# Kernel optimization log

Hardware: AMD Instinct MI355X
Metric: run time of the kernel (lower is better)

The kernel has to match this reference:

```python
import math
import jax, jax.numpy as jnp
from jax import lax

D_MODEL = 1024
BATCH = 8
SEQ = 8192
DEPTH = 2
DEC_BATCH = 16
DEC_SEQ = 2048

GRID_W = 64
Q_BLOCK = 128
HEAD_DIM = 64
EPS = 1e-6

HY_WIDTH = 512
HY_ORDER = 2
SHORT_K = 3
FILT_EMB = 33
FILT_ORDER = 64
FILT_INNER = 2
HY_FAST_DECAY = 0.3
HY_SLOW_DECAY = 1.5
HY_TARGET = 1e-2
HY_SHIFT = 0.0

GQA_HEADS = 8
GQA_KV_HEADS = 2
ROPE_THETA = 10000.0

DIFF_HEADS = 4
REL_BUCKETS = 32
REL_MAX_DIST = 128

N_BRANCH = 3
COL_SIZES = (
    (HY_ORDER + 1) * HY_WIDTH,
    HY_WIDTH,
    GQA_HEADS * HEAD_DIM,
    GQA_KV_HEADS * HEAD_DIM,
    GQA_KV_HEADS * HEAD_DIM,
    GQA_HEADS * HEAD_DIM,
    DIFF_HEADS * 2 * HEAD_DIM,
    DIFF_HEADS * 2 * HEAD_DIM,
    DIFF_HEADS * 2 * HEAD_DIM,
    DIFF_HEADS * 2 * HEAD_DIM,
)
IN_COLS = sum(COL_SIZES)
GQA_WIDTH = GQA_HEADS * HEAD_DIM
DIFF_WIDTH = DIFF_HEADS * 2 * HEAD_DIM


def rms_norm(x, g):
    xf = x.astype(jnp.float32)
    y = xf * lax.rsqrt(jnp.mean(xf * xf, axis=-1, keepdims=True) + EPS)
    return (y * g.astype(jnp.float32)).astype(x.dtype)


def split_columns(u):
    parts, start = [], 0
    for size in COL_SIZES:
        parts.append(u[..., start:start + size])
        start += size
    return parts


def axial_rope_tables(L):
    rows = L // GRID_W
    row = jnp.broadcast_to(jnp.arange(rows, dtype=jnp.float32)[:, None], (rows, GRID_W)).reshape(L)
    col = jnp.broadcast_to(jnp.arange(GRID_W, dtype=jnp.float32)[None, :], (rows, GRID_W)).reshape(L)
    n_freq = HEAD_DIM // 4
    inv_freq = ROPE_THETA ** (-jnp.arange(n_freq, dtype=jnp.float32) / n_freq)
    ang = jnp.concatenate([row[:, None] * inv_freq, col[:, None] * inv_freq], axis=-1)
    return jnp.cos(ang), jnp.sin(ang)


def apply_rope(x, cos, sin):
    half = x.shape[-1] // 2
    x1, x2 = x[..., :half], x[..., half:]
    c, s = cos[None, :, None, :], sin[None, :, None, :]
    return jnp.concatenate([x1 * c - x2 * s, x2 * c + x1 * s], axis=-1).astype(x.dtype)


def t5_bucket(rel):
    nb = REL_BUCKETS // 2
    max_exact = nb // 2
    ret = (rel > 0).astype(jnp.int32) * nb
    n = jnp.abs(rel)
    nf = jnp.maximum(n, 1).astype(jnp.float32)
    large = max_exact + (jnp.log(nf / max_exact) / math.log(REL_MAX_DIST / max_exact)
                         * (nb - max_exact)).astype(jnp.int32)
    large = jnp.minimum(large, nb - 1)
    return ret + jnp.where(n < max_exact, n, large)


def hyena_positions(L):
    t01 = jnp.linspace(0.0, 1.0, L, dtype=jnp.float32)[:, None]
    bands = (FILT_EMB - 1) // 2
    w = 2.0 * math.pi * jnp.arange(L, dtype=jnp.float32)[:, None] / L
    f = jnp.linspace(1e-4, bands - 1, bands, dtype=jnp.float32)[None, :]
    z = jnp.concatenate([t01, jnp.cos(f * w), -jnp.sin(f * w)], axis=-1)
    max_decay = math.log(HY_TARGET) / HY_FAST_DECAY
    min_decay = math.log(HY_TARGET) / HY_SLOW_DECAY
    deltas = jnp.linspace(min_decay, max_decay, HY_WIDTH, dtype=jnp.float32)
    window = jnp.exp(-t01 * jnp.abs(deltas)[None, :]) + HY_SHIFT
    return z, window


def centred_short_conv(u, w, b):
    L = u.shape[1]
    pad = SHORT_K // 2
    up = jnp.pad(u, ((0, 0), (pad, pad), (0, 0)))
    out = up[:, 0:L] * w[0]
    for j in range(1, SHORT_K):
        out = out + up[:, j:j + L] * w[j]
    return out + b


def hyena_filter(z, window, w1, b1, w2, b2, wout, freq):
    a = jnp.sin(freq * (z @ w1 + b1))
    for i in range(FILT_INNER):
        a = jnp.sin(freq * (a @ w2[i] + b2[i]))
    hf = (a @ wout).reshape(-1, 2, HY_WIDTH) * window[:, None, :]
    fwd, bwd = hf[:, 0], hf[:, 1]
    return jnp.concatenate([fwd, jnp.zeros_like(fwd[:1]), bwd[:0:-1]], axis=0).astype(jnp.float32)


def bidir_fftconv(u, c):
    L = u.shape[1]
    uf = jnp.fft.rfft(u.astype(jnp.float32), n=2 * L, axis=1)
    cf = jnp.fft.rfft(c, n=2 * L, axis=0)
    y = jnp.fft.irfft(uf * cf[None], n=2 * L, axis=1)[:, :L]
    return y.astype(u.dtype)


def gqa_attention(q, k, v):
    B, L, H, D = q.shape
    G = H // GQA_KV_HEADS
    nb = L // Q_BLOCK
    qb = q.reshape(B, nb, Q_BLOCK, GQA_KV_HEADS, G, D).transpose(1, 0, 2, 3, 4, 5)
    scale = D ** -0.5

    def block(qi):
        s = jnp.einsum('bqkgd,bskd->bkgqs', qi, k).astype(jnp.float32) * scale
        p = jax.nn.softmax(s, axis=-1).astype(v.dtype)
        return jnp.einsum('bkgqs,bskd->bqkgd', p, v)

    o = lax.map(block, qb)
    return o.transpose(1, 0, 2, 3, 4, 5).reshape(B, L, H * D)


def diff_attention(q, k, v, rel_bias, lam, lam_init, subln_g):
    B, L, H, _, D = q.shape
    nb = L // Q_BLOCK
    qb = q.reshape(B, nb, Q_BLOCK, H, 2, D).transpose(1, 0, 2, 3, 4, 5)
    starts = jnp.arange(nb, dtype=jnp.int32) * Q_BLOCK
    kpos = jnp.arange(L, dtype=jnp.int32)
    scale = D ** -0.5

    def block(args):
        qi, q0 = args
        qpos = q0 + jnp.arange(Q_BLOCK, dtype=jnp.int32)
        bucket = t5_bucket(kpos[None, :] - qpos[:, None])
        bias = jnp.take(rel_bias, bucket, axis=0).transpose(2, 0, 1).astype(jnp.float32)
        s = jnp.einsum('bqhcd,bshcd->bhcqs', qi, k).astype(jnp.float32) * scale + bias[None, :, None]
        p = jax.nn.softmax(s, axis=-1)
        a = p[:, :, 0] - lam * p[:, :, 1]
        return jnp.einsum('bhqs,bshe->bqhe', a.astype(v.dtype), v)

    o = lax.map(block, (qb, starts))
    o = o.transpose(1, 0, 2, 3, 4).reshape(B, L, H, 2 * D)
    o = rms_norm(o, subln_g) * (1.0 - lam_init)
    return o.reshape(B, L, H * 2 * D)


def mixer_layer(x, l, p, rope_cos, rope_sin, z, window, rel_bias):
    B, L, _ = x.shape
    h = rms_norm(x, p['norm_g'][l])
    u = h @ p['w_in'][l]
    (hy_u, hy_gate, gq_q, gq_k, gq_v, gq_gate, df_q, df_k, df_v, df_gate) = split_columns(u)

    hy = centred_short_conv(hy_u, p['hy_conv_w'][l], p['hy_conv_b'][l])
    x0, x1, hv = hy[..., :HY_WIDTH], hy[..., HY_WIDTH:2 * HY_WIDTH], hy[..., 2 * HY_WIDTH:]
    filt = hyena_filter(z, window, p['hy_f_w1'][l], p['hy_f_b1'][l], p['hy_f_w2'][l],
                        p['hy_f_b2'][l], p['hy_f_wout'][l], p['hy_f_freq'][l])
    hv = hv * x1
    hv = bidir_fftconv(hv, filt) + hv * p['hy_bias'][l]
    y_hy = (hv * x0) * jax.nn.silu(hy_gate)

    q = gq_q.reshape(B, L, GQA_HEADS, HEAD_DIM)
    k = gq_k.reshape(B, L, GQA_KV_HEADS, HEAD_DIM)
    v = gq_v.reshape(B, L, GQA_KV_HEADS, HEAD_DIM)
    q = apply_rope(rms_norm(q, p['q_norm_g'][l]), rope_cos, rope_sin)
    k = apply_rope(rms_norm(k, p['k_norm_g'][l]), rope_cos, rope_sin)
    y_gq = gqa_attention(q, k, v) * jax.nn.silu(gq_gate)

    dq = df_q.reshape(B, L, DIFF_HEADS, 2, HEAD_DIM)
    dk = df_k.reshape(B, L, DIFF_HEADS, 2, HEAD_DIM)
    dv = df_v.reshape(B, L, DIFF_HEADS, 2 * HEAD_DIM)
    lam_init = 0.8 - 0.6 * math.exp(-0.3 * l)
    lam = (jnp.exp(jnp.sum(p['lam_q1'][l].astype(jnp.float32) * p['lam_k1'][l].astype(jnp.float32)))
           - jnp.exp(jnp.sum(p['lam_q2'][l].astype(jnp.float32) * p['lam_k2'][l].astype(jnp.float32)))
           + lam_init)
    y_df = diff_attention(dq, dk, dv, rel_bias, lam, lam_init, p['diff_subln_g'][l]) * jax.nn.silu(df_gate)

    gates = jax.nn.sigmoid((h @ p['w_merge'][l] + p['b_merge'][l]).astype(jnp.float32))
    gates = gates.reshape(B, L, N_BRANCH, D_MODEL).astype(x.dtype)
    merged = (gates[:, :, 0] * (y_hy @ p['w_branch_hy'][l])
              + gates[:, :, 1] * (y_gq @ p['w_branch_gqa'][l])
              + gates[:, :, 2] * (y_df @ p['w_branch_diff'][l]))
    return merged @ p['w_out'][l]


def encoder_trunk(x, p, rel_bias, final_g):
    L = x.shape[1]
    rope_cos, rope_sin = axial_rope_tables(L)
    z, window = hyena_positions(L)
    for l in range(DEPTH):
        x = x + mixer_layer(x, l, p, rope_cos, rope_sin, z, window, rel_bias)
    return rms_norm(x, final_g)


def setup_inputs(seed: int = 0) -> dict:
    key = jax.random.key(seed)
    ks = iter(list(jax.random.split(key, 40)))

    def nrm(shape, scale):
        return jax.random.normal(next(ks), shape, jnp.float32) * scale

    def gain(shape, base=1.0):
        return base + 0.02 * jax.random.normal(next(ks), shape, jnp.float32)

    d = {}
    d['x_prompt'] = nrm((BATCH, SEQ, D_MODEL), 1.0)
    d['x_sample'] = nrm((DEC_BATCH, DEC_SEQ, D_MODEL), 1.0)
    d['rel_bias'] = nrm((REL_BUCKETS, DIFF_HEADS), 0.5)
    d['norm_g'] = gain((DEPTH, D_MODEL))
    d['w_in'] = nrm((DEPTH, D_MODEL, IN_COLS), D_MODEL ** -0.5)
    d['hy_conv_w'] = nrm((DEPTH, SHORT_K, (HY_ORDER + 1) * HY_WIDTH), SHORT_K ** -0.5)
    d['hy_conv_b'] = nrm((DEPTH, (HY_ORDER + 1) * HY_WIDTH), 0.02)
    d['hy_f_w1'] = nrm((DEPTH, FILT_EMB, FILT_ORDER), FILT_EMB ** -0.5)
    d['hy_f_b1'] = nrm((DEPTH, FILT_ORDER), 0.1)
    d['hy_f_w2'] = nrm((DEPTH, FILT_INNER, FILT_ORDER, FILT_ORDER), FILT_ORDER ** -0.5)
    d['hy_f_b2'] = nrm((DEPTH, FILT_INNER, FILT_ORDER), 0.1)
    d['hy_f_wout'] = nrm((DEPTH, FILT_ORDER, 2 * HY_WIDTH), 0.05 * FILT_ORDER ** -0.5)
    d['hy_f_freq'] = gain((DEPTH, FILT_ORDER))
    d['hy_bias'] = nrm((DEPTH, HY_WIDTH), 1.0)
    d['q_norm_g'] = gain((DEPTH, HEAD_DIM))
    d['k_norm_g'] = gain((DEPTH, HEAD_DIM))
    d['lam_q1'] = nrm((DEPTH, HEAD_DIM), 0.1)
    d['lam_k1'] = nrm((DEPTH, HEAD_DIM), 0.1)
    d['lam_q2'] = nrm((DEPTH, HEAD_DIM), 0.1)
    d['lam_k2'] = nrm((DEPTH, HEAD_DIM), 0.1)
    d['diff_subln_g'] = gain((DEPTH, 2 * HEAD_DIM))
    d['w_branch_hy'] = nrm((DEPTH, HY_WIDTH, D_MODEL), HY_WIDTH ** -0.5)
    d['w_branch_gqa'] = nrm((DEPTH, GQA_WIDTH, D_MODEL), GQA_WIDTH ** -0.5)
    d['w_branch_diff'] = nrm((DEPTH, DIFF_WIDTH, D_MODEL), DIFF_WIDTH ** -0.5)
    d['w_merge'] = nrm((DEPTH, D_MODEL, N_BRANCH * D_MODEL), D_MODEL ** -0.5)
    d['b_merge'] = nrm((DEPTH, N_BRANCH * D_MODEL), 0.02)
    d['w_out'] = nrm((DEPTH, D_MODEL, D_MODEL), D_MODEL ** -0.5)
    d['final_g'] = gain((D_MODEL,))
    return d


def reference(x_prompt, x_sample, rel_bias, norm_g, w_in, hy_conv_w, hy_conv_b, hy_f_w1, hy_f_b1,
              hy_f_w2, hy_f_b2, hy_f_wout, hy_f_freq, hy_bias, q_norm_g, k_norm_g, lam_q1, lam_k1,
              lam_q2, lam_k2, diff_subln_g, w_branch_hy, w_branch_gqa, w_branch_diff, w_merge, b_merge,
              w_out, final_g):
    p = dict(norm_g=norm_g, w_in=w_in, hy_conv_w=hy_conv_w, hy_conv_b=hy_conv_b, hy_f_w1=hy_f_w1,
# ... rest of the reference not shown
```

## Files before the change

kernel.hip:

```cpp
#include <hip/hip_runtime.h>
#include <hip/hip_cooperative_groups.h>
#include <cstdio>
#include <cstdint>
namespace cg = cooperative_groups;
__device__ __forceinline__ int ltid() { int t = (int)threadIdx.x; asm volatile("" : "+v"(t)); return t; }
__device__ __forceinline__ int lbid() { int b = (int)blockIdx.x; asm volatile("" : "+s"(b)); return b; }
namespace pg8 {
#define PG8_LAS __attribute__((address_space(3)))
typedef unsigned short bf16_t;
typedef short bf16x8 __attribute__((ext_vector_type(8)));
typedef float f32x4 __attribute__((ext_vector_type(4)));
typedef unsigned u32x4 __attribute__((ext_vector_type(4)));
constexpr int BM = 256, BK = 64, HALF = 128, HTB = HALF * BK * 2  , STAGE_BYTES = 8 * HTB, NXCD = 8, WGM = 8;

__host__ __device__ __forceinline__ int lds_byte(int r, int c) { const int st = (r >> 4) * 2 + (c >> 5), rr = r & 15, cc = c & 31, ob = rr * 64 + cc * 2; return st * 1024 + (ob ^ (((ob >> 9) & 1) << 5)); }
__host__ __device__ __forceinline__ void stage_rc(int b, int& R, int& C) { const int st = b / 1024, sb = b % 1024, swz = sb ^ (((sb >> 9) & 1) << 5); R = (st >> 1) * 16 + swz / 64; C = (st & 1) * 32 + (swz % 64) / 2; }
__host__ __device__ __forceinline__ int perm32(int rho) { const int n = rho >> 4, i = rho & 15; return 8 * (i >> 2) + 4 * n + (i & 3); }

struct Unit { int pm, pn; };
struct Gemm { const bf16_t* A; const bf16_t* Bt; int M, N, K; };

struct StaticOrder {
    int nM, nN, nwg, G, c;
    __host__ __device__ void init(int M, int N, int G_, int c_) { nM = M / BM; nN = N / BM; nwg = nM * nN; G = G_; c = c_; }
    __host__ __device__ bool next(int i, Unit& u) const {
        const long L = (long)i * G + c; if (L >= nwg) return false;
        int wgid = (int)L; { const int q = nwg / NXCD, r = nwg % NXCD, xcd = wgid % NXCD, off = wgid / NXCD; wgid = (xcd < r ? xcd * (q + 1) : r * (q + 1) + (xcd - r) * q) + off; }
        const int nig = WGM * nN, gid = wgid / nig, fm = gid * WGM, gsz = (nM - fm) < WGM ? (nM - fm) : WGM;
// ... 106 lines not shown
                    for (int n = 0; n < 2; ++n) acc[a][b][m][n] = (f32x4){0.f, 0.f, 0.f, 0.f};
        cur = nxt; cA = nA; cB = nB; ++ui;
        if constexpr (ALIGN_EPI) { if (wr == 1) PG8_BAR; }
    }
    PG8_WAIT_V(0);
    if constexpr (!ALIGN_EPI) { if (wr == 0) PG8_BAR; }
    PG8_BAR;
    if constexpr (Epi::AFTER_DRAIN) { E.fused(acc, cur, wr, wc, fr, fq, lds, wid, lane); S.done(cur); }
#undef PG8_SA
#undef PG8_SB
#undef PG8_STAGE
#undef PG8_LDA
#undef PG8_LDB
#undef PG8_MMA
#undef PG8_WAIT_V
#undef PG8_WAIT_L
#undef PG8_BAR
#undef PG8_SCHED
}
__device__ __forceinline__ float bf2f(unsigned short h) { return __uint_as_float(((unsigned)h) << 16); }
__device__ __forceinline__ float fast_sigmoid(float x) { return __builtin_amdgcn_rcpf(1.0f + __builtin_amdgcn_exp2f(-1.4426950408889634f * x)); }
struct EpiG1 {
    static constexpr bool PERM = true, AFTER_DRAIN = false;
    bf16_t* U; bf16_t* G; const float* bias;
    __device__ __forceinline__ void operator()(const f32x4 (&acc)[2][2][4][2], const Unit& u, int wr, int wc, int fr, int fq) const {
        const int row0 = u.pm * BM + wr * 64 + fr; int colt = u.pn * BM; const bool isg = colt >= 5376;
        bf16_t* base = U; int ldc = 5376; if (isg) { colt -= 5376; base = G; ldc = 3072; }
        const int col0 = colt + wc * 32 + 8 * fq;
        f32x4 bv[2][2];
#pragma unroll
        for (int bj = 0; bj < 2; ++bj)
#pragma unroll
            for (int n = 0; n < 2; ++n) bv[bj][n] = isg ? *(const f32x4*)(bias + col0 + bj * HALF + 4 * n) : (f32x4){0.f, 0.f, 0.f, 0.f};
#pragma unroll
        for (int ai = 0; ai < 2; ++ai)
#pragma unroll
            for (int m = 0; m < 4; ++m) { bf16_t* rowp = base + (size_t)(row0 + ai * HALF + m * 16) * ldc + col0;
#pragma unroll
                for (int bj = 0; bj < 2; ++bj) { f32x4 v0 = acc[ai][bj][m][0] + bv[bj][0], v1 = acc[ai][bj][m][1] + bv[bj][1];
                    if (isg) {
#pragma unroll
                        for (int e = 0; e < 4; ++e) { v0[e] = fast_sigmoid(v0[e]); v1[e] = fast_sigmoid(v1[e]); } }
                    u32x4 w; w.x = cvt_pk_bf16(v0[0], v0[1]); w.y = cvt_pk_bf16(v0[2], v0[3]); w.z = cvt_pk_bf16(v1[0], v1[1]); w.w = cvt_pk_bf16(v1[2], v1[3]);
                    *(u32x4*)(rowp + bj * HALF) = w; } }
    }
};
struct EpiG2 {
    static constexpr bool PERM = true, AFTER_DRAIN = false;
    const bf16_t* G; float* T; bf16_t* Mg; int npan;
    __device__ __forceinline__ void operator()(const f32x4 (&acc)[2][2][4][2], const Unit& u, int wr, int wc, int fr, int fq) const {
        const int b = u.pm / npan, pm = u.pm - b * npan, pn = u.pn & 3;
        const int row0 = pm * BM + wr * 64 + fr, col0 = pn * BM + wc * 32 + 8 * fq;
#pragma unroll
        for (int ai = 0; ai < 2; ++ai)
#pragma unroll
            for (int m = 0; m < 4; ++m) { const size_t row = (size_t)(row0 + ai * HALF + m * 16);
#pragma unroll
                for (int bj = 0; bj < 2; ++bj) { const int col = col0 + bj * HALF;
                    const u32x4 g = *(const u32x4*)(G + row * 3072 + b * 1024 + col);
                    f32x4 v0 = acc[ai][bj][m][0], v1 = acc[ai][bj][m][1];
                    v0[0] *= __uint_as_float(g.x << 16); v0[1] *= __uint_as_float(g.x & 0xffff0000u); v0[2] *= __uint_as_float(g.y << 16); v0[3] *= __uint_as_float(g.y & 0xffff0000u);
                    v1[0] *= __uint_as_float(g.z << 16); v1[1] *= __uint_as_float(g.z & 0xffff0000u); v1[2] *= __uint_as_float(g.w << 16); v1[3] *= __uint_as_float(g.w & 0xffff0000u);
                    bf16_t* mp = Mg + row * 1024 + col;
                    if (b > 0) { const u32x4 t = *(const u32x4*)mp;
                        v0[0] += __uint_as_float(t.x << 16); v0[1] += __uint_as_float(t.x & 0xffff0000u); v0[2] += __uint_as_float(t.y << 16); v0[3] += __uint_as_float(t.y & 0xffff0000u);
                        v1[0] += __uint_as_float(t.z << 16); v1[1] += __uint_as_float(t.z & 0xffff0000u); v1[2] += __uint_as_float(t.w << 16); v1[3] += __uint_as_float(t.w & 0xffff0000u); }
                    u32x4 w; w.x = cvt_pk_bf16(v0[0], v0[1]); w.y = cvt_pk_bf16(v0[2], v0[3]); w.z = cvt_pk_bf16(v1[0], v1[1]); w.w = cvt_pk_bf16(v1[2], v1[3]);
                    *(u32x4*)mp = w; } }
    }
};
struct OrderG2 {
    int npan, G, c;
    __device__ bool next(int i, Unit& u) const { const int ti = i / 3, b = i - 3 * ti, t = ti * G + c; if (t >= npan * 4) return false;
        const int pm = t >> 2, pn = t & 3; u.pm = b * npan + pm; u.pn = b * 4 + pn; return true; }
    __device__ __forceinline__ void a_ready(const Unit&) const {}
    __device__ __forceinline__ void done(const Unit&) const {}
};
struct EpiG3 {
    static constexpr bool PERM = true, AFTER_DRAIN = false;
    const float* X; float* O;
    __device__ __forceinline__ void operator()(const f32x4 (&acc)[2][2][4][2], const Unit& u, int wr, int wc, int fr, int fq) const {
        const int row0 = u.pm * BM + wr * 64 + fr, col0 = u.pn * BM + wc * 32 + 8 * fq;
#pragma unroll
        for (int ai = 0; ai < 2; ++ai)
#pragma unroll
            for (int m = 0; m < 4; ++m) { const size_t row = (size_t)(row0 + ai * HALF + m * 16);
#pragma unroll
                for (int bj = 0; bj < 2; ++bj) { const size_t p = row * 1024 + col0 + bj * HALF;
                    const f32x4 x0 = *(const f32x4*)(X + p), x1 = *(const f32x4*)(X + p + 4);
                    *(f32x4*)(O + p) = x0 + acc[ai][bj][m][0]; *(f32x4*)(O + p + 4) = x1 + acc[ai][bj][m][1]; } }
    }
};
struct EpiAll {
    static constexpr bool PERM = true, AFTER_DRAIN = false;
    int mode; EpiG1 e1; EpiG2 e2; EpiG3 e3;
    __device__ __forceinline__ void operator()(const f32x4 (&acc)[2][2][4][2], const Unit& u, int wr, int wc, int fr, int fq) const {
        if (mode == 1) e1(acc, u, wr, wc, fr, fq); else if (mode == 2) e2(acc, u, wr, wc, fr, fq); else e3(acc, u, wr, wc, fr, fq); }
};
struct OrderAll {
    int mode; StaticOrder so; OrderG2 o2;
    __device__ __forceinline__ bool next(int i, Unit& u) const { return mode == 2 ? o2.next(i, u) : so.next(i, u); }
    __device__ __forceinline__ void a_ready(const Unit&) const {}
    __device__ __forceinline__ void done(const Unit&) const {}
};
}
#ifndef DUP_MASK
#define DUP_MASK 0
#endif
#ifndef EN_MASK
#define EN_MASK 0xffff
#endif
#define EN(i) ((EN_MASK >> (i)) & 1)
#define LAS __attribute__((address_space(3)))
// ... 4 lines not shown
typedef unsigned u32x2 __attribute__((ext_vector_type(2)));
constexpr int DM = 1024, NTOK_P = 65536, NTOK_S = 32768, NTOK = NTOK_P + NTOK_S, LP = 8192, LS = 2048;
constexpr int CH = 16384, NCHUNK = NTOK / CH, NCH_P = NTOK_P / CH;
constexpr int UP = 5376, NCAT = 8448, GP = 3072;
constexpr int C_X0 = 0, C_X1 = 512, C_HV = 1024, C_HG = 1536, C_GQ = 2048, C_GK = 2560, C_GV = 2688, C_GG = 2816, C_DQ = 3328, C_DK = 3840, C_DV = 4352, C_DG = 4864;
constexpr float EPS = 1e-6f, LOG2E = 1.4426950408889634f;
constexpr int NT = 512, NWAVES = 8;
enum { I_XP = 0, I_XS, I_RELB, I_NORMG, I_WIN, I_CONVW, I_CONVB, I_FW1, I_FB1, I_FW2, I_FB2, I_FWOUT, I_FFREQ, I_HYBIAS, I_QNG, I_KNG, I_LQ1, I_LK1, I_LQ2, I_LK2, I_SUBLN, I_WBHY, I_WBGQ, I_WBDF, I_WMERGE, I_BMERGE, I_WOUT, I_FINALG, N_IN };
constexpr size_t MiB = 1u << 20;
constexpr size_t WS_CTL = 0, CTL_BYTES = 64 * 1024;
constexpr size_t WS_TW = 1 * MiB;
constexpr size_t WS_WCAT = 2 * MiB, WCAT_BYTES = (size_t)NCAT * 1024 * 2;
constexpr size_t WS_WBT = 40 * MiB, WBT_BYTES = (size_t)3 * 1024 * 512 * 2;
constexpr size_t WS_WOT = 46 * MiB, WOT_BYTES = (size_t)1024 * 1024 * 2;
constexpr int SPS_P = LP + 16, SPS_S = LS + 16;
constexpr size_t SPEC_P_BYTES = (size_t)256 * SPS_P * 8, SPEC_S_BYTES = (size_t)256 * SPS_S * 8;
constexpr size_t SPEC_LAYER = 2 * SPEC_P_BYTES + 2 * SPEC_S_BYTES;
constexpr size_t WS_SPEC = 52 * MiB;
constexpr size_t WS_HN = 140 * MiB, WS_U = 172 * MiB, WS_G = 340 * MiB, WS_Y = 436 * MiB, WS_MG = 484 * MiB, WS_TMP = 516 * MiB, WS_DT = 580 * MiB, WS_HVP = 612 * MiB, WS_PMP = 644 * MiB, WS_ROPE = 676 * MiB, WS_HN0 = 680 * MiB, WS_END = 872 * MiB;
constexpr size_t HF_P_BYTES = (size_t)LP * 1024 * 4, HF_S_BYTES = (size_t)LS * 1024 * 4;
static_assert(WS_WCAT + 2 * WCAT_BYTES <= WS_WBT && WS_WBT + 2 * WBT_BYTES <= WS_WOT && WS_WOT + 2 * WOT_BYTES <= WS_SPEC && WS_SPEC + 2 * SPEC_LAYER <= WS_HN, "ws map");
static_assert(WS_HN + (size_t)CH * 1024 * 2 <= WS_U && WS_U + (size_t)CH * UP * 2 <= WS_G && WS_G + (size_t)CH * GP * 2 <= WS_Y && WS_Y + (size_t)3 * CH * 512 * 2 <= WS_MG && WS_MG + (size_t)CH * 1024 * 2 <= WS_TMP && WS_TMP + (size_t)CH * 1024 * 4 <= WS_DT && WS_DT + (size_t)CH * 512 * 4 <= WS_END, "ws map 2");
static_assert(2 * (HF_P_BYTES + HF_S_BYTES) <= (size_t)CH * UP * 2, "hf overlay");
constexpr int LDS_MAIN = 139264, LDS_BYTES = LDS_MAIN + 1024;
constexpr int CW_BAR = 4096;

struct Args { const float* in[N_IN]; float* out; unsigned char* ws; int lo, hi; };
typedef const __attribute__((address_space(4))) unsigned long long* kargp_t;
struct AV { kargp_t p; };
#define AIN(i) ((const float*)(a.p[(i)]))
#define AOUT ((float*)(a.p[N_IN]))
#define AWS ((unsigned char*)(a.p[N_IN + 1]))


__device__ __forceinline__ float bf2f(unsigned short h) { return __uint_as_float(((unsigned)h) << 16); }
__device__ __forceinline__ float bflo(unsigned w) { return __uint_as_float(w << 16); }
__device__ __forceinline__ float bfhi(unsigned w) { return __uint_as_float(w & 0xffff0000u); }
__device__ __forceinline__ unsigned f2bf(float f) { unsigned u = __builtin_bit_cast(unsigned, f); return (u + 0x7fffu + ((u >> 16) & 1u)) >> 16; }
__device__ __forceinline__ unsigned pk2(float lo, float hi) { return f2bf(lo) | (f2bf(hi) << 16); }
__device__ __forceinline__ float silu(float x) { return x * __builtin_amdgcn_rcpf(1.0f + __builtin_amdgcn_exp2f(-LOG2E * x)); }
__device__ __forceinline__ float wave_sum(float v) {
#pragma unroll
    for (int o = 1; o < 64; o <<= 1) v += __shfl_xor(v, o);
    return v;
}
__device__ __forceinline__ double kd(double v) { asm volatile("" : "+s"(v)); return v; }
__device__ __forceinline__ void sincos_rev(double r, float& s, float& c) {
    r -= __builtin_rint(r);
    const double k = __builtin_rint(r * 4.0);
    const double x = (r - k * 0.25) * kd(6.283185307179586476925);
    const double x2 = x * x;
    double sp = kd(1.0 / 6227020800.0); sp = sp * x2 + kd(-1.0 / 39916800); sp = sp * x2 + kd(1.0 / 362880); sp = sp * x2 + kd(-1.0 / 5040); sp = sp * x2 + kd(1.0 / 120); sp = sp * x2 + kd(-1.0 / 6); sp = sp * x2 + 1.0; sp *= x;
    double cp = kd(-1.0 / 87178291200.0); cp = cp * x2 + kd(1.0 / 479001600.0); cp = cp * x2 + kd(-1.0 / 3628800); cp = cp * x2 + kd(1.0 / 40320); cp = cp * x2 + kd(-1.0 / 720); cp = cp * x2 + kd(1.0 / 24); cp = cp * x2 + (-0.5); cp = cp * x2 + 1.0;
    const int q = ((int)k) & 3;
    const float sf = (float)sp, cf = (float)cp;
    s = (q == 0) ? sf : (q == 1) ? cf : (q == 2) ? -sf : -cf;
    c = (q == 0) ? cf : (q == 1) ? -sf : (q == 2) ? -cf : sf;
}
__device__ __forceinline__ float sin_acc(float x) { float s, c; sincos_rev((double)x * 0.15915494309189533577, s, c); return s; }

__device__ __forceinline__ void transpose_item(const float* W, int K, int N, bf16* WT, int row_off, LAS float* scr, int item, int lane) {
    const int nblk = N / 32, kb = item / nblk, nb = item % nblk, k0 = 64 * kb, n0 = 32 * nb;
#pragma unroll 8
    for (int i = 0; i < 32; ++i) { const int kk = 2 * i + (lane >> 5); scr[kk * 33 + (lane & 31)] = W[(size_t)(k0 + kk) * N + n0 + (lane & 31)]; }
    asm volatile("s_waitcnt lgkmcnt(0)" ::: "memory");
    const int c = lane & 7;
// ... 358 lines not shown
        VREAD(0, 0);
        __builtin_amdgcn_sched_barrier(0);
        const int k0 = t * 64; float mulc, bconst, mx = -3e38f; bool nearT = false;
        const bool domax = (t & 7) == 0;
        if (BIAS) { const int rlo = k0 - qw0 - 31, rhi = k0 + 63 - qw0; nearT = !(rhi <= -128 || rlo >= 128); }
        if (BIAS && nearT) {
#pragma unroll
            for (int kb = 0; kb < 2; ++kb)
#pragma unroll
                for (int r4 = 0; r4 < 4; ++r4) {
#pragma unroll
                    for (int e = 0; e < 4; ++e) { const int r = 4 * r4 + e; int rel = k0 + 32 * kb + crow(r, hi) - qpos; rel = rel < -128 ? -128 : (rel > 128 ? 128 : rel); const float v = p[kb][r] * C1 + tb[rel + 128]; p[kb][r] = v; mx = fmaxf(mx, v); }
                    __builtin_amdgcn_sched_barrier(0); }
            mulc = 1.0f; bconst = 0.f;
        } else {
            if (OMAX && domax) {
#pragma unroll
                for (int kb = 0; kb < 2; ++kb)
#pragma unroll
                    for (int r = 0; r < 16; ++r) mx = fmaxf(mx, p[kb][r]); }
            bconst = BIAS ? (k0 < qw0 ? bl : br) : 0.f; mx = mx * C1 + bconst; mulc = C1;
        }
        if (OMAX && (domax || (BIAS && nearT))) {
            mx = fmaxf(mx, __shfl_xor(mx, 32));
            if (__any(mx > m_run)) { const float mn = fmaxf(m_run, mx), al = __builtin_amdgcn_exp2f(m_run - mn); l_run *= al;
#pragma unroll
                for (int db = 0; db < VD / 32; ++db) o[db] *= al;
                m_run = mn; }
        }
        const f32x2 mul2 = (f32x2){mulc, mulc}, add2 = (f32x2){bconst - m_run, bconst - m_run}; f32x2 ls2 = (f32x2){0.f, 0.f};
#pragma unroll
        for (int kb = 0; kb < 2; ++kb)
#pragma unroll
            for (int r = 0; r < 16; r += 2) { f32x2 v = (f32x2){p[kb][r], p[kb][r + 1]}; v = v * mul2 + add2; f32x2 e; e.x = __builtin_amdgcn_exp2f(v.x); e.y = __builtin_amdgcn_exp2f(v.y); ls2 += e; p[kb][r] = e.x; p[kb][r + 1] = e.y; }
        l_run += ls2.x + ls2.y;
        bf16x8 pk[2][2];
#pragma unroll
        for (int kb = 0; kb < 2; ++kb)
#pragma unroll
            for (int ss = 0; ss < 2; ++ss) { u32x4 w; w.x = cvtpk(p[kb][8 * ss + 0], p[kb][8 * ss + 1]); w.y = cvtpk(p[kb][8 * ss + 2], p[kb][8 * ss + 3]); w.z = cvtpk(p[kb][8 * ss + 4], p[kb][8 * ss + 5]); w.w = cvtpk(p[kb][8 * ss + 6], p[kb][8 * ss + 7]);
                pk[kb][ss] = __builtin_bit_cast(bf16x8, w); }
        __builtin_amdgcn_sched_barrier(0);
#pragma unroll
        for (int db = 0; db < VD / 32; ++db) {
            if (db + 1 < VD / 32) { if ((db + 1) & 1) VREAD(1, db + 1); else VREAD(0, db + 1); }
#pragma unroll
            for (int kb = 0; kb < 2; ++kb)
#pragma unroll
                for (int ss = 0; ss < 2; ++ss) { const bf16x8 vf = (db & 1) ? __builtin_shufflevector(vlo[1][2 * kb + ss], vhi[1][2 * kb + ss], 0, 1, 2, 3, 4, 5, 6, 7) : __builtin_shufflevector(vlo[0][2 * kb + ss], vhi[0][2 * kb + ss], 0, 1, 2, 3, 4, 5, 6, 7);
                    o[db] = __builtin_amdgcn_mfma_f32_32x32x16_bf16(vf, pk[kb][ss], o[db], 0, 0, 0); }
            __builtin_amdgcn_sched_barrier(0); }
#undef VREAD
        if (((t + 1) & (G - 1)) == 0) {
            asm volatile("s_waitcnt vmcnt(0)" ::: "memory"); ATT_BAR();
            const int g2 = (t + 1) / G + 1; if (g2 < ng) ATT_DMAGROUP(g2); }
    }
#undef ATT_DMA
#undef ATT_DMAGROUP
#undef ATT_BAR
    l_out = l_run + __shfl_xor(l_run, 32);
}
__device__ __forceinline__ void gqa_unit(const AV& a, LAS unsigned char* lds, int seqrow0, int L, int h, int qb) {
    const int tid = ltid(), lane = tid & 63, r32 = lane & 31, hi = lane >> 5;
    const bf16* U = (const bf16*)(AWS + WS_U); bf16* Y = (bf16*)(AWS + WS_Y) + (size_t)1 * CH * 512;
    constexpr int G = 4, NSL = 2 * G, VROW = 128, VT = 8192, ATT_V = NSL * 8192;
    typedef const __attribute__((address_space(1))) u32x4* g4p;
    const int wv = __builtin_amdgcn_readfirstlane(tid >> 6); const int ldsa = (int)(unsigned)(uintptr_t)lds;
    const int qw0 = qb * 512 + wv * 64;
    const bf16* Kg = U + (size_t)seqrow0 * UP + C_GK + 64 * (h >> 2); const bf16* Vg = U + (size_t)seqrow0 * UP + C_GV + 64 * (h >> 2);
    const bf16* ksrc; { const int X = wv * 1024 + lane * 16, line = X >> 8, c16 = ((X >> 4) & 15) ^ (line & 15), key = 2 * line + (c16 >> 3), ch = c16 & 7; ksrc = Kg + (size_t)key * UP + ch * 8; }
    const bf16* vsrc; { const int X = wv * 1024 + lane * 16, key = X >> 7, posb = X & 127, swz = ((key >> 1) & 1) << 6; vsrc = Vg + (size_t)key * UP + ((posb ^ swz) >> 1); }
#define GQ_DMA(tt_, sl_) do { const size_t go_ = (size_t)(tt_) * 64 * UP; \
        glds16(ksrc + go_, (unsigned)__builtin_amdgcn_readfirstlane(ldsa + ATT_K + (sl_) * 8192 + wv * 1024)); \
        glds16(vsrc + go_, (unsigned)__builtin_amdgcn_readfirstlane(ldsa + ATT_V + (sl_) * VT + wv * 1024)); } while (0)
#define GQ_DMAGROUP(g_) do { _Pragma("unroll") for (int j_ = 0; j_ < G; ++j_) { const int tt_ = (g_) * G + j_; GQ_DMA(tt_, tt_ & (NSL - 1)); } } while (0)
#define GQ_BAR() do { __builtin_amdgcn_s_barrier(); asm volatile("" ::: "memory"); } while (0)
    int koff[2][4];
#pragma unroll
    for (int kb = 0; kb < 2; ++kb)
#pragma unroll
        for (int s = 0; s < 4; ++s) { const int key = 32 * kb + r32, line = key >> 1, c16 = ((key & 1) << 3) | (2 * s + hi); koff[kb][s] = line * 256 + ((c16 ^ (line & 15)) << 4); }
    const int q4 = (lane & 15) >> 2, p4 = lane & 3, g1 = (lane >> 4) & 1;
    const int vsw = (q4 >> 1) & 1;
// ... 49 lines not shown
                for (int r = 0; r < 16; r += 2) { const float e0 = __builtin_amdgcn_exp2f(p[j][kb][r]), e1 = __builtin_amdgcn_exp2f(p[j][kb][r + 1]); ls0 += e0; ls1 += e1; p[j][kb][r] = e0; p[j][kb][r + 1] = e1; }
#pragma unroll
                for (int ss = 0; ss < 2; ++ss) { u32x4 w; w.x = cvtpk(p[j][kb][8 * ss + 0], p[j][kb][8 * ss + 1]); w.y = cvtpk(p[j][kb][8 * ss + 2], p[j][kb][8 * ss + 3]); w.z = cvtpk(p[j][kb][8 * ss + 4], p[j][kb][8 * ss + 5]); w.w = cvtpk(p[j][kb][8 * ss + 6], p[j][kb][8 * ss + 7]);
                    pk[j][kb][ss] = __builtin_bit_cast(bf16x8, w); } }
            lrun[j] += ls0 + ls1; }
        __builtin_amdgcn_sched_barrier(0);
        GQ_VREAD(0, 0); GQ_VREAD(1, 1);
#pragma unroll
        for (int db = 0; db < 2; ++db) {
#pragma unroll
            for (int kb = 0; kb < 2; ++kb)
#pragma unroll
                for (int ss = 0; ss < 2; ++ss) { const bf16x8 vf = db ? __builtin_shufflevector(vlo[1][2 * kb + ss], vhi[1][2 * kb + ss], 0, 1, 2, 3, 4, 5, 6, 7) : __builtin_shufflevector(vlo[0][2 * kb + ss], vhi[0][2 * kb + ss], 0, 1, 2, 3, 4, 5, 6, 7);
#pragma unroll
                    for (int j = 0; j < 2; ++j) o[j][db] = __builtin_amdgcn_mfma_f32_32x32x16_bf16(vf, pk[j][kb][ss], o[j][db], 0, 0, 0); }
            __builtin_amdgcn_sched_barrier(0); }
#undef GQ_VREAD
        if (((t + 1) & (G - 1)) == 0) { asm volatile("s_waitcnt vmcnt(0)" ::: "memory"); GQ_BAR(); const int g2 = (t + 1) / G + 1; if (g2 < ng) GQ_DMAGROUP(g2); }
    }
#undef GQ_DMA
#undef GQ_DMAGROUP
#undef GQ_BAR
#pragma unroll
    for (int j = 0; j < 2; ++j) { const float l = lrun[j] + __shfl_xor(lrun[j], 32); const float inv = 1.0f / l; const size_t row = (size_t)(seqrow0 + qw0 + 32 * j + r32);
#pragma unroll
        for (int db = 0; db < 2; ++db)
#pragma unroll
            for (int g = 0; g < 4; ++g) { const int d = 32 * db + 8 * g + 4 * hi; const u32x2 gw = *(const u32x2*)(U + row * UP + C_GG + 64 * h + d);
                const float y0 = o[j][db][4 * g] * inv * silu(bflo(gw.x)), y1 = o[j][db][4 * g + 1] * inv * silu(bfhi(gw.x)), y2 = o[j][db][4 * g + 2] * inv * silu(bflo(gw.y)), y3 = o[j][db][4 * g + 3] * inv * silu(bfhi(gw.y));
                u32x2 w; w.x = cvtpk(y0, y1); w.y = cvtpk(y2, y3); *(u32x2*)(Y + row * 512 + 64 * h + d) = w; } }
}
__device__ __forceinline__ void diff_unit(const AV& a, LAS unsigned char* lds, int seqrow0, int L, int h, int qb, int layer) {
    const int tid = ltid(), lane = tid & 63, wave = tid >> 6, r32 = lane & 31, hi = lane >> 5;
    const bf16* U = (const bf16*)(AWS + WS_U); bf16* Y = (bf16*)(AWS + WS_Y) + (size_t)2 * CH * 512; float* DT = (float*)(AWS + WS_DT);
    const float* relb = AIN(I_RELB);
    LAS float* tb = (LAS float*)(lds + ATT_TB_DIFF);
    for (int i = tid; i < 257; i += NT) { const int rel = i - 128, n = rel < 0 ? -rel : rel; int b = rel > 0 ? 16 : 0;
        if (n < 8) b += n; else { const int v = 8 + (31 - __builtin_clz((unsigned)(n * n))) - 6; b += v < 15 ? v : 15; }
        tb[i] = relb[b * 4 + h] * LOG2E; }
    const float bl = relb[15 * 4 + h] * LOG2E, br = relb[31 * 4 + h] * LOG2E;
    const float li = 0.8f - 0.6f * __expf(-0.3f * (float)layer);
    float d1, d2; { const float q1 = AIN(I_LQ1)[layer * 64 + lane], k1 = AIN(I_LK1)[layer * 64 + lane], q2 = AIN(I_LQ2)[layer * 64 + lane], k2 = AIN(I_LK2)[layer * 64 + lane]; d1 = wave_sum(q1 * k1); d2 = wave_sum(q2 * k2); }
    const float lam = __expf(d1) - __expf(d2) + li;
    const int qw0 = qb * 256 + wave * 32, qpos = qw0 + r32; const size_t row = (size_t)(seqrow0 + qpos);
    __syncthreads();
    f32x16 o[4]; float l; float ss = 0.f;
#pragma unroll 1
    for (int c = 0; c < 2; ++c) {
#pragma unroll
        for (int db = 0; db < 4; ++db)
#pragma unroll
            for (int r = 0; r < 16; ++r) o[db][r] = 0.f;
        flash_pass<128, true, true, 2>(lds, U + row * UP + C_DQ + 128 * h + 64 * c, U + (size_t)seqrow0 * UP + C_DK + 128 * h + 64 * c, U + (size_t)seqrow0 * UP + C_DV + 128 * h, L, qpos, qw0, bl, br, o, l);
        if (c == 0) { const float inv = 1.0f / l;
#pragma unroll
            for (int db = 0; db < 4; ++db)
#pragma unroll
                for (int g = 0; g < 4; ++g) { const int d = 32 * db + 8 * g + 4 * hi; *(f32x4*)(DT + row * 512 + 128 * h + d) = (f32x4){o[db][4 * g] * inv, o[db][4 * g + 1] * inv, o[db][4 * g + 2] * inv, o[db][4 * g + 3] * inv}; }
        } else { const float inv = lam / l;
#pragma unroll
            for (int db = 0; db < 4; ++db)
#pragma unroll
                for (int g = 0; g < 4; ++g) { const int d = 32 * db + 8 * g + 4 * hi; const f32x4 o0 = *(const f32x4*)(DT + row * 512 + 128 * h + d);
#pragma unroll
                    for (int e = 0; e < 4; ++e) { const float v = o0[e] - o[db][4 * g + e] * inv; o[db][4 * g + e] = v; ss += v * v; } }
        }
    }
    ss += __shfl_xor(ss, 32);
    const float rs = (1.0f / sqrtf(ss * (1.0f / 128.0f) + EPS)) * (1.0f - li);
    const float* sg = AIN(I_SUBLN) + layer * 128;
#pragma unroll
    for (int db = 0; db < 4; ++db)
#pragma unroll
        for (int g = 0; g < 4; ++g) { const int d = 32 * db + 8 * g + 4 * hi; const u32x2 gw = *(const u32x2*)(U + row * UP + C_DG + 128 * h + d); const f32x4 gn = *(const f32x4*)(sg + d);
            const float y0 = o[db][4 * g] * rs * gn.x * silu(bflo(gw.x)), y1 = o[db][4 * g + 1] * rs * gn.y * silu(bfhi(gw.x)), y2 = o[db][4 * g + 2] * rs * gn.z * silu(bflo(gw.y)), y3 = o[db][4 * g + 3] * rs * gn.w * silu(bfhi(gw.y));
            u32x2 w; w.x = cvtpk(y0, y1); w.y = cvtpk(y2, y3); *(u32x2*)(Y + row * 512 + 128 * h + d) = w; }
}
template <int LOG4, int BATCH> __device__ __forceinline__ void hyena_unit(const AV& a, LAS unsigned char* lds, int seqrow0, int pr0, int layer) {
    constexpr int N = 1 << (2 * LOG4), L = N / 2, NPAD = N + N / 16;
    const int tid = ltid(); LAS f32x2* buf = (LAS f32x2*)lds;
    bf16* Y = (bf16*)(AWS + WS_Y) + (size_t)seqrow0 * 512;
    const unsigned char* sp = AWS + WS_SPEC + layer * SPEC_LAYER;
    constexpr int SPS = (LOG4 == 7) ? SPS_P : SPS_S;
    const f32x2* Pg = ((LOG4 == 7) ? (const f32x2*)sp : (const f32x2*)(sp + 2 * SPEC_P_BYTES)) + (size_t)pr0 * SPS;
    const f32x2* Mg = ((LOG4 == 7) ? (const f32x2*)(sp + SPEC_P_BYTES) : (const f32x2*)(sp + 2 * SPEC_P_BYTES + SPEC_S_BYTES)) + (size_t)pr0 * SPS;
    const f32x2* hvp = (const f32x2*)(AWS + WS_HVP) + (size_t)pr0 * CH + seqrow0; const f32x2* pmp = (const f32x2*)(AWS + WS_PMP) + (size_t)pr0 * CH + seqrow0;
#pragma unroll
    for (int b = 0; b < BATCH; ++b)
        for (int t = tid; t < L; t += NT) { buf[b * NPAD + PADI(t)] = hvp[(size_t)b * CH + t]; buf[b * NPAD + PADI(t + L)] = (f32x2){0.f, 0.f}; }
    __syncthreads();
    const f32x2* tw = (const f32x2*)(AWS + WS_TW);
// ... 78 lines not shown
        }
    }
    __syncthreads();
}

__device__ __forceinline__ void step_mix(const AV& a, LAS unsigned char* lds, int c, int layer, unsigned* ctr, int tmask) {
    const Chunk ck = chunk_of(c); const int nqb = ck.L / 256, nqg = ck.L / 512, nD = ck.nseq * 4 * nqb, nG = ck.nseq * 8 * nqg, nF = (ck.L == LP) ? ck.nseq * 256 : ck.nseq * 64, total = nD + nG + nF;
    volatile LAS unsigned* wq = (volatile LAS unsigned*)(lds + LDS_MAIN);
    for (;;) {
        if (ltid() == 0) wq[0] = atomicAdd(ctr, 1u);
        __syncthreads();
        const int u = (int)wq[0];
        __syncthreads();
        if (u >= total) break;
        if (u < nD) { if (tmask & 1) { const int qb = u % nqb, sh = u / nqb, h = sh & 3, s = sh >> 2; diff_unit(a, lds, s * ck.L, ck.L, h, qb, layer); } }
        else if (u < nD + nG) { if (tmask & 2) { const int v = u - nD, qb = v % nqg, sh = v / nqg, h = sh & 7, s = sh >> 3; gqa_unit(a, lds, s * ck.L, ck.L, h, qb); } }
        else { if (tmask & 4) { const int v = u - nD - nG; if (ck.L == LP) hyena_unit<7, 1>(a, lds, (v >> 8) * LP, v & 255, layer); else hyena_unit<6, 4>(a, lds, (v >> 6) * LS, (v & 63) * 4, layer); } }
    }
}
constexpr int STEPS_PER = 6, NPRO = 3, NSTEPS = NPRO + NCHUNK * 2 * STEPS_PER + 1;
__global__ void __launch_bounds__(NT, 2) mega_fwd(Args kargs) {
    extern __shared__ __attribute__((aligned(16))) unsigned char lds_raw[];
    LAS unsigned char* lds = (LAS unsigned char*)lds_raw;
    cg::grid_group grid = cg::this_grid();
    kargp_t kp = (kargp_t)__builtin_amdgcn_kernarg_segment_ptr();
    { volatile LAS unsigned* misc = (volatile LAS unsigned*)(lds + LDS_MAIN + 64); if (ltid() < 16) misc[ltid()] = 0u; }
    __syncthreads();
    XcdBarrier xbar = xcd_barrier_post((unsigned*)(kargs.ws + WS_CTL) + CW_BAR, (volatile LAS unsigned*)(lds + LDS_MAIN + 64 + 32));
    const int step_lo = kargs.lo, step_hi = kargs.hi;
#pragma unroll 1
    for (int step = step_lo; step < step_hi; ++step) {
        asm volatile("" : "+s"(kp));
        AV a; a.p = kp; unsigned char* ws = AWS;
        if (step == 0) { if (EN(0)) step_pro_a(a, lds); }
        else if (step == 1) { if (EN(11)) { step_pro_a2(a, lds); if (DUP_MASK & 32) { xcd_barrier(xbar); step_pro_a2(a, lds); } } }
        else if (step == 2) { if (EN(1)) { step_pro_b(a, lds); if (DUP_MASK & 64) { xcd_barrier(xbar); step_pro_b(a, lds); } } }
        else if (step == NSTEPS - 1) { if (DUP_MASK & 256) { for (int q = 0; q < 100; ++q) xcd_barrier(xbar); } if (EN(2)) step_final(a, (NCHUNK - 1) * CH, NTOK); }
        else {
            const int s2 = step - NPRO, cl = s2 / STEPS_PER, k = s2 - cl * STEPS_PER, c = cl >> 1, layer = cl & 1;
            const Chunk ck = chunk_of(c);
            if (k == 0) { if (layer == 0) { if (c > 0 && EN(2)) step_final(a, (c - 1) * CH, c * CH); continue; }
                if (EN(3)) { step_norm(a, c, layer); if (DUP_MASK & 128) { xcd_barrier(xbar); step_norm(a, c, layer); } } }
            else if (k == 2) { if (EN(5)) { step_prep(a, c, layer); step_prep_hy(a, lds, c, layer); } }
            else if (k == 3) {
#pragma unroll 1
                for (int rep = 0; rep < ((DUP_MASK & 7) ? 2 : 1); ++rep) { if (rep) xcd_barrier(xbar); step_mix(a, lds, c, layer, (unsigned*)(ws + WS_CTL) + step * 16 + 4 * rep, rep ? (DUP_MASK & 7) : 7); } }
            else { if (EN(4)) {
                pg8::Gemm g; pg8::OrderAll S; pg8::EpiAll E; const int G = (int)gridDim.x, bid = lbid();
                S.so.init(CH, k == 1 ? NCAT : 1024, G, bid); S.o2 = pg8::OrderG2{CH / 256, G, bid}; S.mode = (k == 4) ? 2 : 1;
                float* O = AOUT + (size_t)ck.tok0 * DM; const float* X = layer == 0 ? xin_rows(a, ck.tok0) : O;
                E.mode = (k == 1) ? 1 : (k == 4) ? 2 : 3;
                E.e1 = pg8::EpiG1{(pg8::bf16_t*)(ws + WS_U), (pg8::bf16_t*)(ws + WS_G), AIN(I_BMERGE) + layer * GP};
                E.e2 = pg8::EpiG2{(const pg8::bf16_t*)(ws + WS_G), (float*)(ws + WS_TMP), (pg8::bf16_t*)(ws + WS_MG), CH / 256};
                E.e3 = pg8::EpiG3{X, O};
                if (k == 1) g = pg8::Gemm{layer == 0 ? (const pg8::bf16_t*)(ws + WS_HN0) + (size_t)ck.tok0 * DM : (const pg8::bf16_t*)(ws + WS_HN), (const pg8::bf16_t*)(ws + WS_WCAT + layer * WCAT_BYTES), CH, NCAT, 1024};
                else if (k == 4) g = pg8::Gemm{(const pg8::bf16_t*)(ws + WS_Y), (const pg8::bf16_t*)(ws + WS_WBT + layer * WBT_BYTES), 3 * CH, 3072, 512};
                else g = pg8::Gemm{(const pg8::bf16_t*)(ws + WS_MG), (const pg8::bf16_t*)(ws + WS_WOT + layer * WOT_BYTES), CH, 1024, 1024};
                const int nrep = (((DUP_MASK & 8) && k == 1) || ((DUP_MASK & 16) && k == 4)) ? 2 : 1;
#pragma unroll 1
                for (int rep = 0; rep < nrep; ++rep) { if (rep) xcd_barrier(xbar); pg8::gemm_phase<pg8::EpiAll, pg8::OrderAll, true, true>(lds, g, S, E); }
            } }
        }
        if (step + 1 < step_hi) { if (step == 0) grid.sync(); else xcd_barrier(xbar); }
    }
}
#ifndef MK_MULTI
#define MK_MULTI 0
#endif
extern "C" void kernel_launch(void* const* d_in, const int* in_sizes, int n_in, void* d_out, int out_size, void* d_ws, size_t ws_size, hipStream_t stream) {
    static int grid = 0;
    if (grid == 0) {
        if (n_in != N_IN || out_size != NTOK * DM || ws_size < WS_END) { fprintf(stderr, "kernel_launch: unexpected shapes (n_in %d, out %d, ws %zu)\n", n_in, out_size, ws_size); grid = -1; return; }
        int dev = 0, cus = 0, per_cu = 0;
        hipGetDevice(&dev); hipDeviceGetAttribute(&cus, hipDeviceAttributeMultiprocessorCount, dev);
        if (hipFuncSetAttribute((const void*)mega_fwd, hipFuncAttributeMaxDynamicSharedMemorySize, LDS_BYTES) != hipSuccess) { fprintf(stderr, "kernel_launch: hipFuncSetAttribute failed\n"); grid = -1; return; }
        hipOccupancyMaxActiveBlocksPerMultiprocessor(&per_cu, (const void*)mega_fwd, NT, LDS_BYTES);
        (void)hipGetLastError();
        if (per_cu < 1) per_cu = 1;
        grid = cus * 1;
        fprintf(stderr, "kernel_launch: cus %d per_cu %d grid %d\n", cus, per_cu, grid);
    }
    if (grid < 0) return;
    hipMemsetAsync((char*)d_ws + WS_CTL, 0, CTL_BYTES, stream);
    Args a{};
    for (int i = 0; i < N_IN; ++i) a.in[i] = (const float*)d_in[i];
    a.out = (float*)d_out; a.ws = (unsigned char*)d_ws;
// ... 10 lines not shown
```

Before: 15.95 ms.

## Fuse layer-1 RMSNorm into out-projection epilogue and skip the norm step

The layer-0 output-projection epilogue now also writes the gain-scaled residual as bf16 into the HN buffer and atomically accumulates per-row sums of squares. The layer-1 input-projection epilogue then applies the rsqrt row scale to the GEMM accumulator, so the separate norm step and its grid-wide barrier stage are removed. It also swaps __shfl_xor for a ds_bpermute helper and recomputes lane indices in a few places. The risks are atomic contention, bf16 rounding of the unnormalised activations before the GEMM, and reuse of the TMP workspace region for the sum-of-squares buffer, which is zeroed in the prep step.

```diff
diff --git a/kernel.hip b/kernel.hip
--- a/kernel.hip
+++ b/kernel.hip
@@ -4,6 +4,7 @@
 #include <cstdint>
 namespace cg = cooperative_groups;
 __device__ __forceinline__ int ltid() { int t = (int)threadIdx.x; asm volatile("" : "+v"(t)); return t; }
+__device__ __forceinline__ float shx(float v, int o) { const int l = ltid() & 63; return __int_as_float(__builtin_amdgcn_ds_bpermute((l ^ o) << 2, __float_as_int(v))); }
 __device__ __forceinline__ int lbid() { int b = (int)blockIdx.x; asm volatile("" : "+s"(b)); return b; }
 namespace pg8 {
 #define PG8_LAS __attribute__((address_space(3)))
@@ -156,7 +157,7 @@
 __device__ __forceinline__ float fast_sigmoid(float x) { return __builtin_amdgcn_rcpf(1.0f + __builtin_amdgcn_exp2f(-1.4426950408889634f * x)); }
 struct EpiG1 {
     static constexpr bool PERM = true, AFTER_DRAIN = false;
-    bf16_t* U; bf16_t* G; const float* bias;
+    bf16_t* U; bf16_t* G; const float* bias; const float* ssq;
     __device__ __forceinline__ void operator()(const f32x4 (&acc)[2][2][4][2], const Unit& u, int wr, int wc, int fr, int fq) const {
         const int row0 = u.pm * BM + wr * 64 + fr; int colt = u.pn * BM; const bool isg = colt >= 5376;
         bf16_t* base = U; int ldc = 5376; if (isg) { colt -= 5376; base = G; ldc = 3072; }
@@ -170,8 +171,9 @@
         for (int ai = 0; ai < 2; ++ai)
 #pragma unroll
             for (int m = 0; m < 4; ++m) { bf16_t* rowp = base + (size_t)(row0 + ai * HALF + m * 16) * ldc + col0;
-#pragma unroll
-                for (int bj = 0; bj < 2; ++bj) { f32x4 v0 = acc[ai][bj][m][0] + bv[bj][0], v1 = acc[ai][bj][m][1] + bv[bj][1];
+                const float rs = ssq ? __builtin_amdgcn_rsqf(ssq[row0 + ai * HALF + m * 16] * (1.0f / 1024.0f) + 1e-6f) : 1.0f;
+#pragma unroll
+                for (int bj = 0; bj < 2; ++bj) { f32x4 v0 = acc[ai][bj][m][0] * rs + bv[bj][0], v1 = acc[ai][bj][m][1] * rs + bv[bj][1];
                     if (isg) {
 #pragma unroll
                         for (int e = 0; e < 4; ++e) { v0[e] = fast_sigmoid(v0[e]); v1[e] = fast_sigmoid(v1[e]); } }
@@ -212,17 +214,28 @@
 };
 struct EpiG3 {
     static constexpr bool PERM = true, AFTER_DRAIN = false;
-    const float* X; float* O;
+    const float* X; float* O; const float* gn; bf16_t* HN; float* ssq; int fuse;
     __device__ __forceinline__ void operator()(const f32x4 (&acc)[2][2][4][2], const Unit& u, int wr, int wc, int fr, int fq) const {
         const int row0 = u.pm * BM + wr * 64 + fr, col0 = u.pn * BM + wc * 32 + 8 * fq;
+        f32x4 gv[2][2];
+#pragma unroll
+        for (int bj = 0; bj < 2; ++bj)
+#pragma unroll
+            for (int n = 0; n < 2; ++n) gv[bj][n] = fuse ? *(const f32x4*)(gn + col0 + bj * HALF + 4 * n) : (f32x4){0.f, 0.f, 0.f, 0.f};
 #pragma unroll
         for (int ai = 0; ai < 2; ++ai)
 #pragma unroll
-            for (int m = 0; m < 4; ++m) { const size_t row = (size_t)(row0 + ai * HALF + m * 16);
+            for (int m = 0; m < 4; ++m) { const size_t row = (size_t)(row0 + ai * HALF + m * 16); float sq = 0.f;
 #pragma unroll
                 for (int bj = 0; bj < 2; ++bj) { const size_t p = row * 1024 + col0 + bj * HALF;
                     const f32x4 x0 = *(const f32x4*)(X + p), x1 = *(const f32x4*)(X + p + 4);
-                    *(f32x4*)(O + p) = x0 + acc[ai][bj][m][0]; *(f32x4*)(O + p + 4) = x1 + acc[ai][bj][m][1]; } }
+                    const f32x4 o0 = x0 + acc[ai][bj][m][0], o1 = x1 + acc[ai][bj][m][1];
+                    *(f32x4*)(O + p) = o0; *(f32x4*)(O + p + 4) = o1;
+                    if (fuse) { const f32x4 h0 = o0 * gv[bj][0], h1 = o1 * gv[bj][1];
+                        u32x4 w; w.x = cvt_pk_bf16(h0[0], h0[1]); w.y = cvt_pk_bf16(h0[2], h0[3]); w.z = cvt_pk_bf16(h1[0], h1[1]); w.w = cvt_pk_bf16(h1[2], h1[3]);
+                        *(u32x4*)(HN + p) = w;
+                        sq += (o0[0] * o0[0] + o0[1] * o0[1]) + (o0[2] * o0[2] + o0[3] * o0[3]) + (o1[0] * o1[0] + o1[1] * o1[1]) + (o1[2] * o1[2] + o1[3] * o1[3]); } }
+                if (fuse) { sq += shx(sq, 16); sq += shx(sq, 32); if (fq == 0) atomicAdd(ssq + row, sq); } }
     }
 };
 struct EpiAll {
@@ -273,6 +286,7 @@
 static_assert(WS_WCAT + 2 * WCAT_BYTES <= WS_WBT && WS_WBT + 2 * WBT_BYTES <= WS_WOT && WS_WOT + 2 * WOT_BYTES <= WS_SPEC && WS_SPEC + 2 * SPEC_LAYER <= WS_HN, "ws map");
 static_assert(WS_HN + (size_t)CH * 1024 * 2 <= WS_U && WS_U + (size_t)CH * UP * 2 <= WS_G && WS_G + (size_t)CH * GP * 2 <= WS_Y && WS_Y + (size_t)3 * CH * 512 * 2 <= WS_MG && WS_MG + (size_t)CH * 1024 * 2 <= WS_TMP && WS_TMP + (size_t)CH * 1024 * 4 <= WS_DT && WS_DT + (size_t)CH * 512 * 4 <= WS_END, "ws map 2");
 static_assert(2 * (HF_P_BYTES + HF_S_BYTES) <= (size_t)CH * UP * 2, "hf overlay");
+constexpr size_t WS_SSQ = WS_TMP;
 constexpr int LDS_MAIN = 139264, LDS_BYTES = LDS_MAIN + 1024;
 constexpr int CW_BAR = 4096;
 
@@ -292,7 +306,7 @@
 __device__ __forceinline__ float silu(float x) { return x * __builtin_amdgcn_rcpf(1.0f + __builtin_amdgcn_exp2f(-LOG2E * x)); }
 __device__ __forceinline__ float wave_sum(float v) {
 #pragma unroll
-    for (int o = 1; o < 64; o <<= 1) v += __shfl_xor(v, o);
+    for (int o = 1; o < 64; o <<= 1) v += shx(v, o);
     return v;
 }
 __device__ __forceinline__ double kd(double v) { asm volatile("" : "+s"(v)); return v; }
@@ -697,7 +711,7 @@
             bconst = BIAS ? (k0 < qw0 ? bl : br) : 0.f; mx = mx * C1 + bconst; mulc = C1;
         }
         if (OMAX && (domax || (BIAS && nearT))) {
-            mx = fmaxf(mx, __shfl_xor(mx, 32));
+            mx = fmaxf(mx, shx(mx, 32));
             if (__any(mx > m_run)) { const float mn = fmaxf(m_run, mx), al = __builtin_amdgcn_exp2f(m_run - mn); l_run *= al;
 #pragma unroll
                 for (int db = 0; db < VD / 32; ++db) o[db] *= al;
@@ -733,7 +747,7 @@
 #undef ATT_DMA
 #undef ATT_DMAGROUP
 #undef ATT_BAR
-    l_out = l_run + __shfl_xor(l_run, 32);
+    l_out = l_run + shx(l_run, 32);
 }
 __device__ __forceinline__ void gqa_unit(const AV& a, LAS unsigned char* lds, int seqrow0, int L, int h, int qb) {
     const int tid = ltid(), lane = tid & 63, r32 = lane & 31, hi = lane >> 5;
@@ -829,11 +843,12 @@
 #undef GQ_DMAGROUP
 #undef GQ_BAR
 #pragma unroll
-    for (int j = 0; j < 2; ++j) { const float l = lrun[j] + __shfl_xor(lrun[j], 32); const float inv = 1.0f / l; const size_t row = (size_t)(seqrow0 + qw0 + 32 * j + r32);
+    for (int j = 0; j < 2; ++j) { const int lane2 = ltid() & 63, r32b = lane2 & 31, hib = lane2 >> 5;
+        const float l = lrun[j] + shx(lrun[j], 32); const float inv = 1.0f / l; const size_t row = (size_t)(seqrow0 + qw0 + 32 * j + r32b);
 #pragma unroll
         for (int db = 0; db < 2; ++db)
 #pragma unroll
-            for (int g = 0; g < 4; ++g) { const int d = 32 * db + 8 * g + 4 * hi; const u32x2 gw = *(const u32x2*)(U + row * UP + C_GG + 64 * h + d);
+            for (int g = 0; g < 4; ++g) { const int d = 32 * db + 8 * g + 4 * hib; const u32x2 gw = *(const u32x2*)(U + row * UP + C_GG + 64 * h + d);
                 const float y0 = o[j][db][4 * g] * inv * silu(bflo(gw.x)), y1 = o[j][db][4 * g + 1] * inv * silu(bfhi(gw.x)), y2 = o[j][db][4 * g + 2] * inv * silu(bflo(gw.y)), y3 = o[j][db][4 * g + 3] * inv * silu(bfhi(gw.y));
                 u32x2 w; w.x = cvtpk(y0, y1); w.y = cvtpk(y2, y3); *(u32x2*)(Y + row * 512 + 64 * h + d) = w; } }
 }
@@ -846,7 +861,8 @@
         if (n < 8) b += n; else { const int v = 8 + (31 - __builtin_clz((unsigned)(n * n))) - 6; b += v < 15 ? v : 15; }
         tb[i] = relb[b * 4 + h] * LOG2E; }
     const float bl = relb[15 * 4 + h] * LOG2E, br = relb[31 * 4 + h] * LOG2E;
-    const float li = 0.8f - 0.6f * __expf(-0.3f * (float)layer);
+    float lyf = (float)layer; asm volatile("" : "+v"(lyf));
+    const float li = 0.8f - 0.6f * __expf(-0.3f * lyf);
     float d1, d2; { const float q1 = AIN(I_LQ1)[layer * 64 + lane], k1 = AIN(I_LK1)[layer * 64 + lane], q2 = AIN(I_LQ2)[layer * 64 + lane], k2 = AIN(I_LK2)[layer * 64 + lane]; d1 = wave_sum(q1 * k1); d2 = wave_sum(q2 * k2); }
     const float lam = __expf(d1) - __expf(d2) + li;
     const int qw0 = qb * 256 + wave * 32, qpos = qw0 + r32; const size_t row = (size_t)(seqrow0 + qpos);
@@ -873,7 +889,7 @@
                     for (int e = 0; e < 4; ++e) { const float v = o0[e] - o[db][4 * g + e] * inv; o[db][4 * g + e] = v; ss += v * v; } }
         }
     }
-    ss += __shfl_xor(ss, 32);
+    ss += shx(ss, 32);
     const float rs = (1.0f / sqrtf(ss * (1.0f / 128.0f) + EPS)) * (1.0f - li);
     const float* sg = AIN(I_SUBLN) + layer * 128;
 #pragma unroll
@@ -998,7 +1014,6 @@
 __global__ void __launch_bounds__(NT, 2) mega_fwd(Args kargs) {
     extern __shared__ __attribute__((aligned(16))) unsigned char lds_raw[];
     LAS unsigned char* lds = (LAS unsigned char*)lds_raw;
-    cg::grid_group grid = cg::this_grid();
     kargp_t kp = (kargp_t)__builtin_amdgcn_kernarg_segment_ptr();
     { volatile LAS unsigned* misc = (volatile LAS unsigned*)(lds + LDS_MAIN + 64); if (ltid() < 16) misc[ltid()] = 0u; }
     __syncthreads();
@@ -1015,9 +1030,8 @@
         else {
             const int s2 = step - NPRO, cl = s2 / STEPS_PER, k = s2 - cl * STEPS_PER, c = cl >> 1, layer = cl & 1;
             const Chunk ck = chunk_of(c);
-            if (k == 0) { if (layer == 0) { if (c > 0 && EN(2)) step_final(a, (c - 1) * CH, c * CH); continue; }
-                if (EN(3)) { step_norm(a, c, layer); if (DUP_MASK & 128) { xcd_barrier(xbar); step_norm(a, c, layer); } } }
-            else if (k == 2) { if (EN(5)) { step_prep(a, c, layer); step_prep_hy(a, lds, c, layer); } }
+            if (k == 0) { if (layer == 0) { if (c > 0 && EN(2)) step_final(a, (c - 1) * CH, c * CH); } continue;     }
+            else if (k == 2) { if (EN(5)) { step_prep(a, c, layer); step_prep_hy(a, lds, c, layer); if (layer == 0) { float* q = (float*)(ws + WS_SSQ); for (int i = lbid() * NT + ltid(); i < CH; i += (int)gridDim.x * NT) q[i] = 0.f; } } }
             else if (k == 3) {
 #pragma unroll 1
                 for (int rep = 0; rep < ((DUP_MASK & 7) ? 2 : 1); ++rep) { if (rep) xcd_barrier(xbar); step_mix(a, lds, c, layer, (unsigned*)(ws + WS_CTL) + step * 16 + 4 * rep, rep ? (DUP_MASK & 7) : 7); } }
@@ -1026,9 +1040,9 @@
                 S.so.init(CH, k == 1 ? NCAT : 1024, G, bid); S.o2 = pg8::OrderG2{CH / 256, G, bid}; S.mode = (k == 4) ? 2 : 1;
                 float* O = AOUT + (size_t)ck.tok0 * DM; const float* X = layer == 0 ? xin_rows(a, ck.tok0) : O;
                 E.mode = (k == 1) ? 1 : (k == 4) ? 2 : 3;
-                E.e1 = pg8::EpiG1{(pg8::bf16_t*)(ws + WS_U), (pg8::bf16_t*)(ws + WS_G), AIN(I_BMERGE) + layer * GP};
+                E.e1 = pg8::EpiG1{(pg8::bf16_t*)(ws + WS_U), (pg8::bf16_t*)(ws + WS_G), AIN(I_BMERGE) + layer * GP, layer == 1 ? (const float*)(ws + WS_SSQ) : (const float*)nullptr};
                 E.e2 = pg8::EpiG2{(const pg8::bf16_t*)(ws + WS_G), (float*)(ws + WS_TMP), (pg8::bf16_t*)(ws + WS_MG), CH / 256};
-                E.e3 = pg8::EpiG3{X, O};
+                E.e3 = pg8::EpiG3{X, O, AIN(I_NORMG) + DM, (pg8::bf16_t*)(ws + WS_HN), (float*)(ws + WS_SSQ), layer == 0 ? 1 : 0};
                 if (k == 1) g = pg8::Gemm{layer == 0 ? (const pg8::bf16_t*)(ws + WS_HN0) + (size_t)ck.tok0 * DM : (const pg8::bf16_t*)(ws + WS_HN), (const pg8::bf16_t*)(ws + WS_WCAT + layer * WCAT_BYTES), CH, NCAT, 1024};
                 else if (k == 4) g = pg8::Gemm{(const pg8::bf16_t*)(ws + WS_Y), (const pg8::bf16_t*)(ws + WS_WBT + layer * WBT_BYTES), 3 * CH, 3072, 512};
                 else g = pg8::Gemm{(const pg8::bf16_t*)(ws + WS_MG), (const pg8::bf16_t*)(ws + WS_WOT + layer * WOT_BYTES), CH, 1024, 1024};
@@ -1037,7 +1051,7 @@
                 for (int rep = 0; rep < nrep; ++rep) { if (rep) xcd_barrier(xbar); pg8::gemm_phase<pg8::EpiAll, pg8::OrderAll, true, true>(lds, g, S, E); }
             } }
         }
-        if (step + 1 < step_hi) { if (step == 0) grid.sync(); else xcd_barrier(xbar); }
+        if (step + 1 < step_hi) { if (step == 0) cg::this_grid().sync(); else xcd_barrier(xbar); }
     }
 }
 #ifndef MK_MULTI
```

After: 15.91 ms. No clear change (-0.2%).
